# Optimization experiments

Hardware: AMD Instinct MI355X
Metric: run time of the kernel (lower is better)

Reference implementation:

```python
"""One layer of a hybrid decoder trunk with parallel head groups (Hymba-style).

Per layer (pre-RMSNorm everywhere, plain residual adds):
  x = x + 0.5 * SwiGLU_1(RMSNorm(x))                       # macaron half-step FFN (before mixing)
  h = RMSNorm(x)
  [attn_q|attn_k|attn_v|m_q|m_k|m_v|m_o|m_i|m_f] = h @ W_in  # ONE combined input projection
  y_A = differential attention (4 heads, NoPE, causal, 128-query blocks)
  y_B = mLSTM matrix memory (4 heads, causal conv on q/k, exp input gate,
        sigmoid forget gate, max stabiliser, chunkwise-parallel scan)
  x = x + concat(y_A, y_B) @ W_out                         # ONE output projection
  x = x + 0.5 * SwiGLU_2(RMSNorm(x))                       # macaron half-step FFN (after mixing)
out = RMSNorm_final(x)

Inputs: x (BATCH, SEQ, D_MODEL) float32 plus per-layer parameters stacked on a
leading DEPTH axis. Output: (BATCH, SEQ, D_MODEL).
"""
import math
import jax, jax.numpy as jnp
from jax import lax
import numpy as np

D_MODEL = 2048
BATCH = 1
SEQ = 16384
DEPTH = 1

D_MIX = D_MODEL
A_HEADS = 4
A_HEAD_DIM = 128
A_VDIM = 2 * A_HEAD_DIM
A_WIDTH = A_HEADS * A_VDIM
Q_BLOCK = 128
M_HEADS = 4
M_QK_DIM = 128
M_VDIM = 256
M_WIDTH = M_HEADS * M_VDIM
M_CHUNK = 128
CONV_K = 4
GATE_CAP = 15.0
D_FF = 256 * ((8 * D_MODEL // 3 + 255) // 256)
EPS = 1e-6

SPLIT_SIZES = [
    A_HEADS * 2 * A_HEAD_DIM,
    A_HEADS * 2 * A_HEAD_DIM,
    A_WIDTH,
    M_HEADS * M_QK_DIM,
    M_HEADS * M_QK_DIM,
    M_WIDTH,
    M_WIDTH,
    M_HEADS,
    M_HEADS,
]
N_IN = sum(SPLIT_SIZES)


def rmsnorm(x, g):
    x32 = x.astype(jnp.float32)
    y = x32 * lax.rsqrt(jnp.mean(x32 * x32, axis=-1, keepdims=True) + EPS)
    return (y * g.astype(jnp.float32)).astype(x.dtype)


def swiglu(h, w_gate, w_up, w_down):
    return (jax.nn.silu(h @ w_gate) * (h @ w_up)) @ w_down


def diff_attention(q, k, v, lam, head_gain, lam_init):
    B, S = q.shape[0], q.shape[1]
    nb = S // Q_BLOCK
    q = q * (A_HEAD_DIM ** -0.5)
    qb = q.reshape(B, nb, Q_BLOCK, A_HEADS, 2, A_HEAD_DIM).transpose(1, 0, 2, 3, 4, 5)
    kpos = jnp.arange(S)

    def block(args):
        qi, i = args
        s = jnp.einsum('bqhcd,bkhcd->bhcqk', qi, k).astype(jnp.float32)
        qpos = i * Q_BLOCK + jnp.arange(Q_BLOCK)
        mask = kpos[None, :] <= qpos[:, None]
        a = jax.nn.softmax(jnp.where(mask, s, -jnp.inf), axis=-1)
        w = a[:, :, 0] - lam * a[:, :, 1]
        return jnp.einsum('bhqk,bkhe->bqhe', w.astype(v.dtype), v)

    o = lax.map(block, (qb, jnp.arange(nb)))
    o = o.transpose(1, 0, 2, 3, 4).reshape(B, S, A_HEADS, A_VDIM)
    o = rmsnorm(o, head_gain) * (1.0 - lam_init)
    return o.reshape(B, S, A_WIDTH)


def causal_dwconv(x, w, b):
    y = lax.conv_general_dilated(
        x, w.astype(x.dtype), window_strides=(1,), padding=[(CONV_K - 1, 0)],
        dimension_numbers=('NWC', 'WIO', 'NWC'), feature_group_count=x.shape[-1])
    return y + b.astype(x.dtype)


def mlstm_chunkwise(q, k, v, i_pre, f_pre):
    B, S = q.shape[0], q.shape[1]
    nc = S // M_CHUNK
    L = M_CHUNK
    q = q.astype(jnp.float32) * (M_QK_DIM ** -0.5)
    k = k.astype(jnp.float32)
    v = v.astype(jnp.float32)

    def to_chunks(t):
        return t.reshape(B, nc, L, M_HEADS, t.shape[-1]).transpose(1, 0, 3, 2, 4)

    def gate_chunks(t):
        return t.reshape(B, nc, L, M_HEADS).transpose(1, 0, 3, 2)

    log_f = jax.nn.log_sigmoid(f_pre)
    xs = (to_chunks(q), to_chunks(k), to_chunks(v), gate_chunks(i_pre), gate_chunks(log_f))
    tri = jnp.tril(jnp.ones((L, L), dtype=bool))

    def step(carry, inp):
        C, n, m = carry
        qc, kc, vc, ig, lf = inp
        b = jnp.cumsum(lf, axis=-1)
        d_log = b[..., :, None] - b[..., None, :] + ig[..., None, :]
        d_log = jnp.where(tri, d_log, -jnp.inf)
        inter = b + m[..., None]
        m_t = jnp.maximum(inter, jnp.max(d_log, axis=-1))
        s_w = jnp.einsum('bhtd,bhsd->bhts', qc, kc) * jnp.exp(d_log - m_t[..., None])
        g = jnp.exp(inter - m_t)
        num = g[..., None] * jnp.einsum('bhtd,bhde->bhte', qc, C) + jnp.einsum('bhts,bhse->bhte', s_w, vc)
        den = g * jnp.einsum('bhtd,bhd->bht', qc, n) + jnp.sum(s_w, axis=-1)
        den = jnp.maximum(jnp.abs(den), jnp.exp(-m_t))
        h = num / den[..., None]
        b_last = b[..., -1]
        w_log = b_last[..., None] - b + ig
        m_new = jnp.maximum(b_last + m, jnp.max(w_log, axis=-1))
        ws = jnp.exp(w_log - m_new[..., None])
        g_state = jnp.exp(b_last + m - m_new)
        C_new = g_state[..., None, None] * C + jnp.einsum('bhs,bhsd,bhse->bhde', ws, kc, vc)
        n_new = g_state[..., None] * n + jnp.einsum('bhs,bhsd->bhd', ws, kc)
        return (C_new, n_new, m_new), h

    init = (jnp.zeros((B, M_HEADS, M_QK_DIM, M_VDIM), jnp.float32),
            jnp.zeros((B, M_HEADS, M_QK_DIM), jnp.float32),
            jnp.zeros((B, M_HEADS), jnp.float32))
    _, h = lax.scan(step, init, xs)
    return h.transpose(1, 0, 3, 2, 4).reshape(B, S, M_HEADS, M_VDIM)


def setup_inputs(seed: int = 0) -> dict:
    key = jax.random.key(seed)
    ks = jax.random.split(key, 24)
    f32 = jnp.float32

    def nrm(k, shape, scale):
        return jax.random.normal(k, shape, f32) * scale

    def gain(k, shape):
        return 1.0 + 0.02 * jax.random.normal(k, shape, f32)

    f_bias = jnp.linspace(3.0, 6.0, M_HEADS, dtype=f32)[None, :] + nrm(ks[13], (DEPTH, M_HEADS), 0.1)
    return {
        'x': nrm(ks[0], (BATCH, SEQ, D_MODEL), 1.0),
        'ffn1_norm': gain(ks[1], (DEPTH, D_MODEL)),
        'ffn1_w_gate': nrm(ks[2], (DEPTH, D_MODEL, D_FF), D_MODEL ** -0.5),
        'ffn1_w_up': nrm(ks[3], (DEPTH, D_MODEL, D_FF), D_MODEL ** -0.5),
        'ffn1_w_down': nrm(ks[4], (DEPTH, D_FF, D_MODEL), D_FF ** -0.5),
        'mix_norm': gain(ks[5], (DEPTH, D_MODEL)),
        'w_in': nrm(ks[6], (DEPTH, D_MODEL, N_IN), D_MODEL ** -0.5),
        'lam_q1': nrm(ks[7], (DEPTH, A_HEAD_DIM), 0.1),
        'lam_k1': nrm(ks[8], (DEPTH, A_HEAD_DIM), 0.1),
        'lam_q2': nrm(ks[9], (DEPTH, A_HEAD_DIM), 0.1),
        'lam_k2': nrm(ks[10], (DEPTH, A_HEAD_DIM), 0.1),
        'attn_head_norm': gain(ks[11], (DEPTH, A_HEADS, A_VDIM)),
        'conv_w': nrm(ks[12], (DEPTH, CONV_K, 1, 2 * M_HEADS * M_QK_DIM), CONV_K ** -0.5),
        'conv_b': nrm(ks[14], (DEPTH, 2 * M_HEADS * M_QK_DIM), 0.01),
        'b_igate': nrm(ks[15], (DEPTH, M_HEADS), 0.1),
        'b_fgate': f_bias,
        'mlstm_head_norm': gain(ks[16], (DEPTH, M_HEADS, M_VDIM)),
        'w_out': nrm(ks[17], (DEPTH, D_MIX, D_MODEL), D_MIX ** -0.5),
        'ffn2_norm': gain(ks[18], (DEPTH, D_MODEL)),
        'ffn2_w_gate': nrm(ks[19], (DEPTH, D_MODEL, D_FF), D_MODEL ** -0.5),
        'ffn2_w_up': nrm(ks[20], (DEPTH, D_MODEL, D_FF), D_MODEL ** -0.5),
        'ffn2_w_down': nrm(ks[21], (DEPTH, D_FF, D_MODEL), D_FF ** -0.5),
        'final_norm': gain(ks[22], (D_MODEL,)),
    }


def reference(x, ffn1_norm, ffn1_w_gate, ffn1_w_up, ffn1_w_down, mix_norm, w_in,
              lam_q1, lam_k1, lam_q2, lam_k2, attn_head_norm, conv_w, conv_b,
              b_igate, b_fgate, mlstm_head_norm, w_out, ffn2_norm, ffn2_w_gate,
              ffn2_w_up, ffn2_w_down, final_norm):
    B, S, _ = x.shape
    split_idx = list(np.cumsum(SPLIT_SIZES)[:-1])
    for l in range(DEPTH):
        x = x + 0.5 * swiglu(rmsnorm(x, ffn1_norm[l]), ffn1_w_gate[l], ffn1_w_up[l], ffn1_w_down[l])

        h = rmsnorm(x, mix_norm[l])
        a_q, a_k, a_v, m_q, m_k, m_v, m_o, m_i, m_f = jnp.split(h @ w_in[l], split_idx, axis=-1)

        lam_init = 0.8 - 0.6 * math.exp(-0.3 * l)
        lam = (jnp.exp(jnp.sum(lam_q1[l].astype(jnp.float32) * lam_k1[l].astype(jnp.float32)))
               - jnp.exp(jnp.sum(lam_q2[l].astype(jnp.float32) * lam_k2[l].astype(jnp.float32)))
               + lam_init)
        y_a = diff_attention(
            a_q.reshape(B, S, A_HEADS, 2, A_HEAD_DIM),
            a_k.reshape(B, S, A_HEADS, 2, A_HEAD_DIM),
            a_v.reshape(B, S, A_HEADS, A_VDIM),
            lam, attn_head_norm[l], lam_init)

        qk = jax.nn.silu(causal_dwconv(jnp.concatenate([m_q, m_k], axis=-1), conv_w[l], conv_b[l]))
        mq, mk = jnp.split(qk, 2, axis=-1)
        i_pre = m_i.astype(jnp.float32) + b_igate[l].astype(jnp.float32)
        f_pre = m_f.astype(jnp.float32) + b_fgate[l].astype(jnp.float32)
        i_pre = GATE_CAP * jnp.tanh(i_pre / GATE_CAP)
        f_pre = GATE_CAP * jnp.tanh(f_pre / GATE_CAP)
        hm = mlstm_chunkwise(
            mq.reshape(B, S, M_HEADS, M_QK_DIM),
            mk.reshape(B, S, M_HEADS, M_QK_DIM),
            m_v.reshape(B, S, M_HEADS, M_VDIM),
            i_pre, f_pre)
        hm = rmsnorm(hm, mlstm_head_norm[l]).reshape(B, S, M_WIDTH).astype(x.dtype)
        y_b = hm * jax.nn.sigmoid(m_o)

        x = x + jnp.concatenate([y_a, y_b], axis=-1) @ w_out[l]

        x = x + 0.5 * swiglu(rmsnorm(x, ffn2_norm[l]), ffn2_w_gate[l], ffn2_w_up[l], ffn2_w_down[l])
    return rmsnorm(x, final_norm)
```

## Files before the change

kernel.hip:

```cpp
#include <hip/hip_runtime.h>
#include <hip/hip_bf16.h>
#include <hip/hip_cooperative_groups.h>
#include <cstdio>
#include <cstdint>
namespace cg = cooperative_groups;

#ifndef MK_SPLIT
#define MK_SPLIT 0
#endif

namespace pg8 {
#define PG8_LAS __attribute__((address_space(3)))
typedef unsigned short bf16_t;
typedef short bf16x8 __attribute__((ext_vector_type(8)));
typedef float f32x4 __attribute__((ext_vector_type(4)));
typedef unsigned u32x4 __attribute__((ext_vector_type(4)));
constexpr int BM = 256, BK = 64, HALF = 128, HTB = HALF * BK * 2  , STAGE_BYTES = 8 * HTB, NXCD = 8, WGM = 8;

__host__ __device__ __forceinline__ int lds_byte(int r, int c) { const int st = (r >> 4) * 2 + (c >> 5), rr = r & 15, cc = c & 31, ob = rr * 64 + cc * 2; return st * 1024 + (ob ^ (((ob >> 9) & 1) << 5)); }
__host__ __device__ __forceinline__ void stage_rc(int b, int& R, int& C) { const int st = b / 1024, sb = b % 1024, swz = sb ^ (((sb >> 9) & 1) << 5); R = (st >> 1) * 16 + swz / 64; C = (st & 1) * 32 + (swz % 64) / 2; }
__host__ __device__ __forceinline__ int perm32(int rho) { const int n = rho >> 4, i = rho & 15; return 8 * (i >> 2) + 4 * n + (i & 3); }

struct Unit { int pm, pn; };
struct Gemm { const bf16_t* A; const bf16_t* Bt; int M, N, K; };
// ... 558 lines not shown
constexpr int A4_XS = 4096 + 512;
constexpr int A4_AL = A2_X + 4 * A4_XS;
constexpr int A4_LDS = A4_AL + 8 * 128;
__device__ __forceinline__ void attn4_block(const A2Ref& c, char* lds, const int mk_wave) {
    int lane_ = (int)(__builtin_amdgcn_mbcnt_hi(~0u, __builtin_amdgcn_mbcnt_lo(~0u, 0u)) & 63u); asm volatile("" : "+v"(lane_));
    const int lane = lane_ & 63, wid = mk_wave & 7, tid = wid * 64 + lane, r32 = lane & 31, hi = lane >> 5, rg = wid & 3, vh = wid >> 2;
    char* V_lds = lds + A2_V; char* K_lds = lds + A2_K; char* X = lds + A2_X + rg * A4_XS;
    float* XM = (float*)(X + 4096); float* XL = XM + 64; float* AL = (float*)(lds + A4_AL + wid * 128);
    const int NT = (c.P0 + 127) / 64 + 1;
    const int qlo = c.P0 + rg * 32, qm = qlo + r32 - 4 * hi;
    const int sr = tid >> 4, sc = (tid & 15) * 8, vst0 = v_st(sr, sc), vst1 = v_st(32 + sr, sc), kws = KSWZ(sr, sc * 2);
    const unsigned so = (unsigned)(sr * 128 + sc) * 2u;
    const int vb0 = (int)(uintptr_t)V_lds + vh * SHM_V + v_rd_base(lane);
    bf16x8 qr[8];
#pragma unroll
    for (int d0 = 0; d0 < 8; ++d0) qr[d0] = load8<bf16>(c.Q + (size_t)(rg * 32 + r32) * 128 + d0 * 16 + hi * 8);
    float m_reg = -1e30f, l_reg = 0.f; f32x16 o[4] = {};
    bf16x8 sk0, sk1, sa0, sa1, sb0, sb1;
    constexpr float C2 = 1.4426950408889634f * SCALE;
#define A4_G(base, kb, rows) (*(const bf16x8*)((const char*)((base) + (size_t)((kb) + (rows)) * 128) + so))
#define A4_LOAD(kb) do { sk0 = A4_G(c.K, kb, 0); sk1 = A4_G(c.K, kb, 32); sa0 = A4_G(c.V0, kb, 0); sa1 = A4_G(c.V0, kb, 32); sb0 = A4_G(c.V1, kb, 0); sb1 = A4_G(c.V1, kb, 32); } while (0)
#define A4_WRITE(buf) do { *(bf16x8*)(K_lds + (buf) * SHM_K + kws) = sk0; *(bf16x8*)(K_lds + (buf) * SHM_K + kws + 32 * 256) = sk1; \
        *(bf16x8*)(V_lds + (buf) * 2 * SHM_V + vst0) = sa0; *(bf16x8*)(V_lds + (buf) * 2 * SHM_V + vst1) = sa1; \
        *(bf16x8*)(V_lds + (buf) * 2 * SHM_V + SHM_V + vst0) = sb0; *(bf16x8*)(V_lds + (buf) * 2 * SHM_V + SHM_V + vst1) = sb1; } while (0)
#define A4_VMW() asm volatile("s_waitcnt vmcnt(0)" ::: "memory")
#define A4_PK(P, B_, OUT) do { unsigned a0_ = cvtpk(P[B_+0], P[B_+1]), a1_ = cvtpk(P[B_+2], P[B_+3]), b0_ = cvtpk(P[B_+4], P[B_+5]), b1_ = cvtpk(P[B_+6], P[B_+7]); \
        auto r0_ = __builtin_amdgcn_permlane32_swap(a0_, b0_, false, false); auto r1_ = __builtin_amdgcn_permlane32_swap(a1_, b1_, false, false); \
        u32x4 w_ = {r0_[0], r1_[0], r0_[1], r1_[1]}; OUT = *reinterpret_cast<bf16x8*>(&w_); } while (0)
    A4_LOAD(0); A4_VMW(); A4_WRITE(0); A4_LOAD(64);
    __syncthreads();
#define A4_STEP(t, B) do { \
        f32x16 p = f32x16{}; \
        { const char* kb_[4]; \
          _Pragma("unroll") for (int dd = 0; dd < 4; ++dd) kb_[dd] = K_lds + (B) * SHM_K + vh * (32 * 256) + KSWZ(r32, (dd * 16 + hi * 8) * 2); \
          _Pragma("unroll") for (int d0 = 0; d0 < 8; ++d0) { const bf16x8 b_ = *reinterpret_cast<const bf16x8*>(kb_[d0 & 3] + (d0 >> 2) * 128); p = __builtin_amdgcn_mfma_f32_32x32x16_bf16(b_, qr[d0], p, 0, 0, 0); } } \
        if (64 * (t) + 32 * vh + 31 > qlo) { const int dq_ = qm - 64 * (t) - 32 * vh; \
            _Pragma("unroll") for (int r = 0; r < 16; ++r) { const int cc_ = (r & 3) + 8 * (r >> 2); if ((unsigned)(dq_ - cc_) >= 16384u) p[r] = -__builtin_inff(); } } \
        float pmax_ = p[0]; \
        _Pragma("unroll") for (int r = 1; r < 16; ++r) pmax_ = fmaxf(pmax_, p[r]); \
        { auto rr_ = __builtin_amdgcn_permlane32_swap(__float_as_uint(pmax_), __float_as_uint(pmax_), false, false); pmax_ = fmaxf(__uint_as_float(rr_[0]), __uint_as_float(rr_[1])); } \
        if (hi == 0) XM[vh * 32 + r32] = pmax_; \
        __syncthreads(); \
        if ((t) + 1 < NT) { A4_VMW(); A4_WRITE((B) ^ 1); if ((t) + 2 < NT) A4_LOAD(((t) + 2) * 64); } \
        pmax_ = fmaxf(pmax_, XM[(vh ^ 1) * 32 + r32]); \
        float mn_, alpha_; \
        if (__builtin_expect(__all((pmax_ - m_reg) * SCALE <= THR), 1)) { mn_ = m_reg; alpha_ = 1.f; } \
        else { mn_ = fmaxf(m_reg, pmax_); alpha_ = __builtin_amdgcn_exp2f((m_reg - mn_) * C2); m_reg = mn_; } \
        { const float mnL_ = -mn_ * C2; float ps_ = 0.f; \
          _Pragma("unroll") for (int r = 0; r < 16; ++r) { p[r] = __builtin_amdgcn_exp2f(fmaf(p[r], C2, mnL_)); ps_ += p[r]; } \
          auto rr_ = __builtin_amdgcn_permlane32_swap(__float_as_uint(ps_), __float_as_uint(ps_), false, false); ps_ = __uint_as_float(rr_[0]) + __uint_as_float(rr_[1]); \
          l_reg = l_reg * alpha_ + ps_; } \
        bf16x8 pa0, pa1, pa2, pa3, pm0_, pm1_; \
        A4_PK(p, 0, pm0_); A4_PK(p, 8, pm1_); \
        *(bf16x8*)(X + vh * 2048 + lane * 16) = pm0_; *(bf16x8*)(X + vh * 2048 + 1024 + lane * 16) = pm1_; \
        if (hi == 0) AL[r32] = alpha_; \
        __syncthreads(); \
        { const bf16x8 po0_ = *(const bf16x8*)(X + (vh ^ 1) * 2048 + lane * 16), po1_ = *(const bf16x8*)(X + (vh ^ 1) * 2048 + 1024 + lane * 16); \
          if (vh == 0) { pa0 = pm0_; pa1 = pm1_; pa2 = po0_; pa3 = po1_; } else { pa0 = po0_; pa1 = po1_; pa2 = pm0_; pa3 = pm1_; } } \
        if (__any(alpha_ < 1.f)) { \
            _Pragma("unroll") for (int d_ = 0; d_ < 4; ++d_) _Pragma("unroll") for (int r = 0; r < 16; ++r) o[d_][r] *= AL[crow(r, hi)]; } \
        pv_tile<2 * (B), false>(o, vb0, pa0, pa1, pa2, pa3, true); \
    } while (0)
    for (int t = 0; t < NT; t += 2) { A4_STEP(t, 0); A4_STEP(t + 1, 1); }
    if (hi == 0) XL[vh * 32 + r32] = l_reg;
    __syncthreads();
    float rli[16];
#pragma unroll
    for (int r = 0; r < 16; ++r) rli[r] = __builtin_amdgcn_rcpf(XL[crow(r, hi)] + XL[32 + crow(r, hi)]);
    bf16* Ow = c.O + (size_t)(rg * 32) * LDO + vh * 128;
#pragma unroll
    for (int r = 0; r < 16; ++r) { const int orow = crow(r, hi);
#pragma unroll
        for (int d0 = 0; d0 < 4; ++d0) { const float v = o[d0][r] * rli[r]; const float vn = __shfl_xor(v, 1);
            if ((r32 & 1) == 0) *(unsigned*)(Ow + (size_t)orow * LDO + d0 * 32 + r32) = cvtpk(v, vn); } }
    __syncthreads();
#undef A4_G
#undef A4_LOAD
#undef A4_WRITE
#undef A4_VMW
#undef A4_PK
#undef A4_STEP
}

}

constexpr int S_ = 16384, DM = 2048, FF = 5632, NIN = 6152, NINP = 6144, PLD = 3072;
constexpr int NWAVES = 8, NTHR = 512;
constexpr int C_MQ = 0, C_MK = 512, C_MV = 1024, C_MO = 2048;
constexpr size_t MiB = 1u << 20, KiB = 1u << 10;
constexpr size_t WS_ROWSS1 = 0, WS_ROWSS2 = 64 * KiB, WS_SC = 192 * KiB  , WS_DN = 256 * KiB, WS_GATES = 512 * KiB;
constexpr size_t WS_BAR = 128 * KiB;
constexpr size_t WS_WGU = 1 * MiB, WS_WD = 45 * MiB, WS_WIN = 67 * MiB, WS_WOUT = 92 * MiB;
constexpr size_t WS_XN = 100 * MiB;
constexpr size_t WS_BIG = 164 * MiB;
constexpr size_t WS_Y = 356 * MiB;
constexpr size_t WS_CT = 420 * MiB;
constexpr size_t WS_QC = 452 * MiB, WS_KC = 468 * MiB;
constexpr size_t WS_NST = 484 * MiB;
constexpr size_t WS_GW = 484 * MiB + 512 * KiB;
constexpr size_t WS_END = 485 * MiB;
constexpr int LDS_BYTES = 147456;

#define LAS __attribute__((address_space(3)))
typedef unsigned short bfu;
typedef unsigned v4u __attribute__((ext_vector_type(4)));
typedef unsigned v2u __attribute__((ext_vector_type(2)));
typedef float f32x4 __attribute__((ext_vector_type(4)));
typedef short bf16x8 __attribute__((ext_vector_type(8)));
#define MFMA16(a, b, c) __builtin_amdgcn_mfma_f32_16x16x32_bf16(a, b, c, 0, 0, 0)
#define LDS_WAIT() asm volatile("s_waitcnt lgkmcnt(0)" ::: "memory")
__device__ __forceinline__ unsigned f2bf(float f) { unsigned u = __builtin_bit_cast(unsigned, f); return (u + 0x7fffu + ((u >> 16) & 1u)) >> 16; }
__device__ __forceinline__ unsigned pk2(float lo, float hi) { return f2bf(lo) | (f2bf(hi) << 16); }
__device__ __forceinline__ float bf2f(unsigned b) { return __builtin_bit_cast(float, b << 16); }
__device__ __forceinline__ int mk_lane() { return (int)(__builtin_amdgcn_mbcnt_hi(~0u, __builtin_amdgcn_mbcnt_lo(~0u, 0u)) & 63u); }
__device__ __forceinline__ float wave_sum(float v) {
#pragma unroll
    for (int o = 1; o < 64; o <<= 1) v += __shfl_xor(v, o);
    return v;
}
__device__ __forceinline__ float silu(float x) { return x / (1.0f + __expf(-x)); }

__device__ __forceinline__ void cvt_item(const float* __restrict__ W, int ldw, int ncols, const float* __restrict__ gain, bfu* WT, int K, int dst_row0, int k0, int n0, LAS float* scr, int lane) {
    const int nq = (lane & 15) * 4, kr = lane >> 4, n = n0 + nq;
#pragma unroll 8
    for (int i = 0; i < 16; ++i) { const int kk = 4 * i + kr; f32x4 v = (f32x4){0.f, 0.f, 0.f, 0.f};
        if (n < ncols) v = *(const f32x4*)(W + (size_t)(k0 + kk) * ldw + n);
        if (gain) v = v * gain[k0 + kk];
        LAS float* d = scr + kk * 65 + nq; d[0] = v[0]; d[1] = v[1]; d[2] = v[2]; d[3] = v[3]; }
    LDS_WAIT(); asm volatile("" ::: "memory");
    const int c = lane & 7;
#pragma unroll
    for (int j = 0; j < 8; ++j) { const int nn = (lane >> 3) + 8 * j; const LAS float* s = scr + (8 * c) * 65 + nn;
        v4u o; o.x = pk2(s[0 * 65], s[1 * 65]); o.y = pk2(s[2 * 65], s[3 * 65]); o.z = pk2(s[4 * 65], s[5 * 65]); o.w = pk2(s[6 * 65], s[7 * 65]);
        *(v4u*)(WT + (size_t)(dst_row0 + nn) * K + k0 + 8 * c) = o; }
    LDS_WAIT(); asm volatile("" ::: "memory");
}
__device__ __forceinline__ void cvt_ffn_item(int it, const float* wg, const float* wu, const float* wd, const float* gain, bfu* Wgu, bfu* Wd, LAS float* scr, int lane) {
    if (it < 2 * 2816) { const int up = it >= 2816; const int r = up ? it - 2816 : it; const int kb = r / 88, nb = r % 88, n0 = nb * 64;
        cvt_item(up ? wu : wg, FF, FF, gain, Wgu, DM, 256 * (n0 >> 7) + (n0 & 127) + (up ? 128 : 0), kb * 64, n0, scr, lane); }
    else { const int r = it - 2 * 2816; const int kb = r / 32, nb = r % 32; cvt_item(wd, DM, DM, nullptr, Wd, FF, nb * 64, kb * 64, nb * 64, scr, lane); }
}

constexpr int GWP = 4112;
__device__ __forceinline__ void gates_rows(LAS unsigned char* lds, const bfu* __restrict__ XB, const float* __restrict__ rowss, const float* __restrict__ b_i, const float* __restrict__ b_f, float* GATES, int rb, int wave, int lane) {
    const int fr = lane & 15, fq = lane >> 4, rg = wave & 3, kh = wave >> 2;
    const LAS unsigned char* wl = lds + 16384;
    const bfu* xp = XB + (size_t)(rb * 64 + rg * 16 + fr) * DM + kh * 1024 + 8 * fq;
    f32x4 acc = (f32x4){0.f, 0.f, 0.f, 0.f};
    for (int k0 = 0; k0 < 32; k0 += 16) {
        bf16x8 xa[16];
#pragma unroll
        for (int ks = 0; ks < 16; ++ks) xa[ks] = *(const bf16x8*)(xp + (k0 + ks) * 32);
#pragma unroll
        for (int ks = 0; ks < 16; ++ks) { const bf16x8 wb = *(const LAS bf16x8*)(wl + fr * GWP + (kh * 1024 + (k0 + ks) * 32 + 8 * fq) * 2); acc = MFMA16(xa[ks], wb, acc); }
    }
    LAS f32x4* red = (LAS f32x4*)lds;
    if (kh == 1) red[rg * 64 + lane] = acc;
    __syncthreads();
    if (kh == 0 && fr < 8) {
        const f32x4 o = red[rg * 64 + lane]; const float bias = fr < 4 ? b_i[fr] : b_f[fr - 4];
#pragma unroll
        for (int j = 0; j < 4; ++j) { const int row = rb * 64 + rg * 16 + 4 * fq + j;
            const float pre = (acc[j] + o[j]) / sqrtf(rowss[row] * (1.0f / DM) + 1e-6f) + bias; const float capped = 15.0f * tanhf(pre * (1.0f / 15.0f));
            GATES[(size_t)row * 8 + fr] = fr < 4 ? capped : -log1pf(expf(-capped)); }
    }
    __syncthreads();
// ... 216 lines not shown
    for (int j = 0; j < 4; ++j) { const int t = 16 * wid + 4 * fq + j; g4[j] = fa[256 + t]; den[j] = fmaxf(fabsf(g4[j] * fa[512 + t] + rsum[j]), fa[384 + t]); }
#pragma unroll
    for (int nt = 0; nt < 16; ++nt)
#pragma unroll
        for (int j = 0; j < 4; ++j) num[nt][j] *= g4[j];
    __syncthreads();
#pragma unroll
    for (int nt = 0; nt < 8; ++nt)
#pragma unroll
        for (int j = 0; j < 4; ++j) *(LAS unsigned short*)(Ks + (16 * wid + 4 * fq + j) * MP + (16 * nt + fr) * 2) = (unsigned short)f2bf(sa[nt][j]);
    for (int task = tid; task < 4096; task += NTHR) {
        const int sidx = task & 127, e0 = (task >> 7) * 8;
        const v4u v = *(const v4u*)(PROJ + (size_t)(row0 + sidx) * PLD + C_MV + h * 256 + e0);
        LAS unsigned short* d = (LAS unsigned short*)(BUF + e0 * MP + sidx * 2);
        d[0 * (MP / 2)] = (unsigned short)(v.x & 0xffffu); d[1 * (MP / 2)] = (unsigned short)(v.x >> 16); d[2 * (MP / 2)] = (unsigned short)(v.y & 0xffffu); d[3 * (MP / 2)] = (unsigned short)(v.y >> 16);
        d[4 * (MP / 2)] = (unsigned short)(v.z & 0xffffu); d[5 * (MP / 2)] = (unsigned short)(v.z >> 16); d[6 * (MP / 2)] = (unsigned short)(v.w & 0xffffu); d[7 * (MP / 2)] = (unsigned short)(v.w >> 16);
    }
    __syncthreads();
#pragma unroll
    for (int ks = 0; ks < 4; ++ks) { const bf16x8 pa = *(const LAS bf16x8*)(Ks + (16 * wid + fr) * MP + (32 * ks + 8 * fq) * 2);
#pragma unroll
        for (int nt = 0; nt < 16; ++nt) { const bf16x8 b = *(const LAS bf16x8*)(BUF + (16 * nt + fr) * MP + (32 * ks + 8 * fq) * 2); num[nt] = MFMA16(pa, b, num[nt]); if ((nt & 3) == 3) __builtin_amdgcn_sched_barrier(0); } }
    float ssq[4];
#pragma unroll
    for (int j = 0; j < 4; ++j) { const float rd = 1.0f / den[j]; float s = 0.f;
#pragma unroll
        for (int nt = 0; nt < 16; ++nt) { const float v = num[nt][j] * rd; num[nt][j] = v; s += v * v; }
        s += __shfl_xor(s, 1); s += __shfl_xor(s, 2); s += __shfl_xor(s, 4); s += __shfl_xor(s, 8); ssq[j] = 1.0f / sqrtf(s * (1.0f / 256.0f) + 1e-6f); }
    __syncthreads();
    LAS float* HS = (LAS float*)(lds + 4096);
#pragma unroll
    for (int nt = 0; nt < 16; ++nt)
#pragma unroll
        for (int j = 0; j < 4; ++j) HS[(16 * wid + 4 * fq + j) * 260 + 16 * nt + fr] = num[nt][j] * ssq[j];
    __syncthreads();
    for (int task = tid; task < 4096; task += NTHR) {
        const int r = task >> 5, c8 = (task & 31) * 8; const size_t row = (size_t)(row0 + r);
        const f32x4 h0 = *(const LAS f32x4*)(HS + r * 260 + c8), h1 = *(const LAS f32x4*)(HS + r * 260 + c8 + 4);
        const f32x4 g0 = *(const f32x4*)(hgain + h * 256 + c8), g1 = *(const f32x4*)(hgain + h * 256 + c8 + 4);
        const v4u mo = *(const v4u*)(PROJ + row * PLD + C_MO + h * 256 + c8);
        v4u o;
        o.x = pk2(h0[0] * g0[0] / (1.0f + __expf(-bf2f(mo.x & 0xffffu))), h0[1] * g0[1] / (1.0f + __expf(-bf2f(mo.x >> 16))));
        o.y = pk2(h0[2] * g0[2] / (1.0f + __expf(-bf2f(mo.y & 0xffffu))), h0[3] * g0[3] / (1.0f + __expf(-bf2f(mo.y >> 16))));
        o.z = pk2(h1[0] * g1[0] / (1.0f + __expf(-bf2f(mo.z & 0xffffu))), h1[1] * g1[1] / (1.0f + __expf(-bf2f(mo.z >> 16))));
        o.w = pk2(h1[2] * g1[2] / (1.0f + __expf(-bf2f(mo.w & 0xffffu))), h1[3] * g1[3] / (1.0f + __expf(-bf2f(mo.w >> 16))));
        *(v4u*)(Y + row * DM + 1024 + h * 256 + c8) = o;
    }
    __syncthreads();
}

__device__ __forceinline__ att::BlockRef<att::bf16, att::bf16> att_ref(int i, int pass, const bfu* PROJ, bfu* OATT) {
    int ph, x;
    if (gridDim.x == 256) { ph = ((i >> 8) & 1) * 8 + (blockIdx.x & 7); x = blockIdx.x >> 3; }
    else { ph = (i >> 5) & 15; x = i & 31; }
    const int qb = pass ? 63 - x : x, h = ph >> 2, c = (ph >> 1) & 1, vh = ph & 1;
    att::BlockRef<att::bf16, att::bf16> r;
    constexpr size_t MSZ = (size_t)16384 * 128;
    r.Q = (const att::bf16*)(PROJ + (size_t)(2 * h + c) * MSZ + (size_t)qb * 256 * 128);
    r.K = (const att::bf16*)(PROJ + (size_t)(8 + 2 * h + c) * MSZ);
    r.V = (const att::bf16*)(PROJ + (size_t)(16 + 2 * h + vh) * MSZ);
    r.O = (att::bf16*)(OATT + (size_t)qb * 256 * 2048 + h * 512 + c * 256 + vh * 128);
    r.P0 = qb * 256;
    return r;
}
__device__ __forceinline__ void attn_phase(char* lds, const bfu* PROJ, bfu* OATT, const int TOTAL, const int mk_wave) {
    using namespace att;
    int i = blockIdx.x; if (i >= TOTAL) return;
    int pass = 0;
    BlockRef<bf16, bf16> cur = att_ref(i, 0, PROJ, OATT);
    Seam<bf16> S;
    causal_swa_prime<bf16, bf16>(cur, S_, lds, S, mk_wave);
    for (;;) {
        const bool more_pass = pass == 0, more_item = i + (int)gridDim.x < TOTAL, last = !more_pass && !more_item;
        int in_ = i, passn = pass + 1;
        if (!more_pass) { passn = 0; in_ = more_item ? i + (int)gridDim.x : i; }
        const BlockRef<bf16, bf16> nxt = last ? cur : att_ref(in_, passn, PROJ, OATT);
        causal_swa_block<bf16, bf16>(cur, nxt, S_, S_, lds, S, mk_wave);
        if (last) break;
        cur = nxt; i = in_; pass = passn;
    }
}

#ifndef ATTN2
#define ATTN2 3
#endif
__device__ __forceinline__ att::A2Ref att2_ref(int i, int pass, const bfu* PROJ, bfu* OATT) {
    int hc, x;
    if (gridDim.x == 256) { hc = blockIdx.x & 7; x = ((i >> 8) & 1) * 32 + (blockIdx.x >> 3); }
    else { hc = (i >> 6) & 7; x = i & 63; }
    const int qb = pass ? 127 - x : x, h = hc >> 1, c = hc & 1;
    constexpr size_t MSZ = (size_t)16384 * 128;
    att::A2Ref r;
    r.Q = (const att::bf16*)(PROJ + (size_t)(2 * h + c) * MSZ + (size_t)qb * 128 * 128);
    r.K = (const att::bf16*)(PROJ + (size_t)(8 + 2 * h + c) * MSZ);
    r.V0 = (const att::bf16*)(PROJ + (size_t)(16 + 2 * h) * MSZ); r.V1 = (const att::bf16*)(PROJ + (size_t)(16 + 2 * h + 1) * MSZ);
    r.O = (att::bf16*)(OATT + (size_t)qb * 128 * 2048 + h * 512 + c * 256);
    r.P0 = qb * 128;
    return r;
}
__device__ __forceinline__ void attn2_phase(char* lds, const bfu* PROJ, bfu* OATT, const int TOTAL, const int mk_wave) {
    for (int i = blockIdx.x; i < TOTAL; i += gridDim.x)
        for (int pass = 0; pass < 2; ++pass) { const att::A2Ref r = att2_ref(i, pass, PROJ, OATT); if (ATTN2 == 3) att::attn4_block(r, lds, mk_wave); else if (ATTN2 == 2) att::attn3_block(r, lds, mk_wave); else att::attn2_block(r, lds, mk_wave); }
}

__global__ void __launch_bounds__(NTHR, 2) mega_fwd(Args args) {
    extern __shared__ __attribute__((aligned(16))) unsigned char lds_raw[];
    LAS unsigned char* lds = (LAS unsigned char*)lds_raw;
    const int wave = __builtin_amdgcn_readfirstlane((int)threadIdx.x >> 6);
    const int G = gridDim.x, gw = blockIdx.x * NWAVES + wave, NGW = G * NWAVES;
#define AS4 __attribute__((address_space(4)))
#define PH_BEGIN int koff_ = 0; asm volatile("" : "+s"(koff_)); const AS4 char* kp_ = (const AS4 char*)__builtin_amdgcn_kernarg_segment_ptr() + koff_; \
    unsigned char* ws = *(unsigned char* const AS4*)(kp_ + 192); float* out = *(float* const AS4*)(kp_ + 184); (void)out; (void)ws; const int lane = mk_lane(), tid = wave * 64 + lane; (void)tid; (void)lane;
#define KIN(i) (*(const float* const AS4*)(kp_ + 8 * (i)))
#define Wgu ((bfu*)(ws + WS_WGU))
#define Wd ((bfu*)(ws + WS_WD))
#define Win ((bfu*)(ws + WS_WIN))
#define Wout ((bfu*)(ws + WS_WOUT))
#define XN ((bfu*)(ws + WS_XN))
#define BIG ((bfu*)(ws + WS_BIG))
#define Y ((bfu*)(ws + WS_Y))
#define CT ((bfu*)(ws + WS_CT))
#define QC ((bfu*)(ws + WS_QC))
#define KC ((bfu*)(ws + WS_KC))
#define NST ((float*)(ws + WS_NST))
#define rowss1 ((float*)(ws + WS_ROWSS1))
#define rowss2 ((float*)(ws + WS_ROWSS2))
#define SC ((float*)(ws + WS_SC))
#define DN ((float*)(ws + WS_DN))
#define GATES ((float*)(ws + WS_GATES))
#define DELTA ((float*)(ws + WS_XN))
#define OATT ((bfu*)(ws + WS_XN))
#define PROJM (BIG + (size_t)24 * 16384 * 128)
    const int lo = args.ph_lo, hi = args.ph_hi;
    if (hi - lo > 1) {
        if (wave == 0 && mk_lane() == 0) { volatile LAS unsigned* st = (volatile LAS unsigned*)(lds + LDS_BYTES - 64); st[0] = 0u; st[1] = 0u;
            (void)xb_add(&((unsigned*)(args.ws + WS_BAR))[XB_XCNT(xb_xcc_id())], 1u); }
        __syncthreads();
    }
#ifndef PHMASK
#define PHMASK 0xfff
#endif
#define IN(k) (((PHMASK >> (k)) & 1) && lo <= (k) && (k) < hi)
#ifndef PROBE_MASK
#define PROBE_MASK 0
#endif
#define NREP(k) (((PROBE_MASK >> (k)) & 1) ? 2 : 1)
#define STAGGER_DELAY(N) do { const int sn_ = (int)((blockIdx.x >> 3) & 3) * (N); for (int sd_ = 0; sd_ < sn_; ++sd_) __builtin_amdgcn_s_sleep(85); } while (0)
#define SYNC(k) do { if (IN(k) && IN((k) + 1)) { if (lo < 0) cg::this_grid().sync();     \
        { int kb_ = 0; asm volatile("" : "+s"(kb_)); unsigned char* wsb_ = *(unsigned char* const AS4*)((const AS4 char*)__builtin_amdgcn_kernarg_segment_ptr() + kb_ + 192); \
               xcd_barrier((unsigned*)(wsb_ + WS_BAR), (volatile LAS unsigned*)(lds + LDS_BYTES - 64), wave == 0 && mk_lane() == 0); \
               if ((PROBE_MASK >> 14) & 1) xcd_barrier((unsigned*)(wsb_ + WS_BAR), (volatile LAS unsigned*)(lds + LDS_BYTES - 64), wave == 0 && mk_lane() == 0); } } } while (0)

    if (IN(0)) for (int rep_ = 0; rep_ < NREP(0); ++rep_) { PH_BEGIN
        const float* x = KIN(0);
        LAS float* scr = (LAS float*)(lds + wave * 16640);
        constexpr int I_FFN = 3 * 2816, I_IN = 32 * 96, I_OUT = 32 * 32;
        for (int it = gw; it < I_FFN + I_IN + I_OUT; it += NGW) {
            if (it < I_FFN) cvt_ffn_item(it, KIN(2), KIN(3), KIN(4), KIN(1), Wgu, Wd, scr, lane);
            else if (it < I_FFN + I_IN) { const int r = it - I_FFN, kb = r / 96, nb = r % 96; cvt_item(KIN(6), NIN, NIN, KIN(5), Win, DM, nb * 64, kb * 64, nb * 64, scr, lane); }
            else { const int r = it - I_FFN - I_IN, kb = r / 32, nb = r % 32; cvt_item(KIN(17), DM, DM, nullptr, Wout, DM, nb * 64, kb * 64, nb * 64, scr, lane); }
        }
        for (int m = gw; m < S_; m += NGW) {
            const f32x4* xr = (const f32x4*)(x + (size_t)m * DM) + lane; f32x4 v[8]; float s = 0.f;
#pragma unroll
            for (int j = 0; j < 8; ++j) { v[j] = xr[64 * j]; s += (v[j][0] * v[j][0] + v[j][1] * v[j][1]) + (v[j][2] * v[j][2] + v[j][3] * v[j][3]); }
            const float rs = 1.0f / sqrtf(wave_sum(s) * (1.0f / DM) + 1e-6f);
            v2u* o8 = (v2u*)(XN + (size_t)m * DM) + lane;
#pragma unroll
            for (int j = 0; j < 8; ++j) { v2u w; w.x = pk2(v[j][0] * rs, v[j][1] * rs); w.y = pk2(v[j][2] * rs, v[j][3] * rs); o8[64 * j] = w; }
        }
        for (int i = blockIdx.x * NTHR + tid; i < 2 * S_; i += G * NTHR) rowss1[i] = 0.f;
        for (int k = blockIdx.x * NTHR + tid; k < DM + 8; k += G * NTHR) {
            unsigned char* gwp = ws + WS_GW; f32x4 w0 = (f32x4){0.f, 0.f, 0.f, 0.f}, w1 = w0;
            if (k < DM) { const float gk = KIN(5)[k]; w0 = *(const f32x4*)(KIN(6) + (size_t)k * NIN + 6144) * gk; w1 = *(const f32x4*)(KIN(6) + (size_t)k * NIN + 6148) * gk; }
#pragma unroll
            for (int j = 0; j < 4; ++j) { *(unsigned short*)(gwp + j * GWP + k * 2) = (unsigned short)f2bf(w0[j]); *(unsigned short*)(gwp + (4 + j) * GWP + k * 2) = (unsigned short)f2bf(w1[j]);
                *(unsigned short*)(gwp + (8 + j) * GWP + k * 2) = 0; *(unsigned short*)(gwp + (12 + j) * GWP + k * 2) = 0; }
        }
    }
    SYNC(0);
    if (IN(1)) { PH_BEGIN
        pg8::Gemm g{XN, Wgu, S_, 2 * FF, DM}; pg8::StaticOrder So; So.init(S_, 2 * FF, G, (int)blockIdx.x);
        pg8::EpiSwiGLU E{BIG, FF, nullptr, 0.f};
        STAGGER_DELAY(1); for (int rep_ = 0; rep_ < NREP(1); ++rep_) pg8::gemm_phase<pg8::EpiSwiGLU, pg8::StaticOrder, true, true>(lds, g, So, E, wave);
    }
// ... 116 lines not shown
```

Baseline: 4.101 ms.

## Add software-pipelined attention block overlapping next QK with current PV

Adds an attn5_block variant and makes it the default. It issues the QK^T MFMAs for tile t+1 before the PV MFMAs of tile t, and splits the row max and softmax into separate stages with a cross-wave max exchange through LDS. The aim is to hide softmax and exp latency behind matrix work. It also skips rescaling O unless some alpha is below 1, at the cost of more barriers and live registers per step.

Result: no change. 4.032 ms (-1.7%).

```diff
diff --git a/kernel.hip b/kernel.hip
--- a/kernel.hip
+++ b/kernel.hip
@@ -664,6 +664,101 @@
 #undef A4_STEP
 }
 
+__device__ __forceinline__ void attn5_block(const A2Ref& c, char* lds, const int mk_wave) {
+    int lane_ = (int)(__builtin_amdgcn_mbcnt_hi(~0u, __builtin_amdgcn_mbcnt_lo(~0u, 0u)) & 63u); asm volatile("" : "+v"(lane_));
+    const int lane = lane_ & 63, wid = mk_wave & 7, tid = wid * 64 + lane, r32 = lane & 31, hi = lane >> 5, rg = wid & 3, vh = wid >> 2;
+    char* V_lds = lds + A2_V; char* K_lds = lds + A2_K; char* X = lds + A2_X + rg * A4_XS;
+    float* XM = (float*)(X + 4096); float* XL = XM + 64; float* AL = (float*)(lds + A4_AL + wid * 128);
+    const int NT = (c.P0 + 127) / 64 + 1;
+    const int qlo = c.P0 + rg * 32, qm = qlo + r32 - 4 * hi;
+    const int sr = tid >> 4, sc = (tid & 15) * 8, vst0 = v_st(sr, sc), vst1 = v_st(32 + sr, sc), kws = KSWZ(sr, sc * 2);
+    const unsigned so = (unsigned)(sr * 128 + sc) * 2u;
+    const int vb0 = (int)(uintptr_t)V_lds + vh * SHM_V + v_rd_base(lane);
+    bf16x8 qr[8];
+#pragma unroll
+    for (int d0 = 0; d0 < 8; ++d0) qr[d0] = load8<bf16>(c.Q + (size_t)(rg * 32 + r32) * 128 + d0 * 16 + hi * 8);
+    float m_reg = -1e30f, l_reg = 0.f; f32x16 o[4] = {};
+    bf16x8 sk0, sk1, sa0, sa1, sb0, sb1;
+    constexpr float C2 = 1.4426950408889634f * SCALE;
+#define A4_G(base, kb, rows) (*(const bf16x8*)((const char*)((base) + (size_t)((kb) + (rows)) * 128) + so))
+#define A4_LOAD(kb) do { sk0 = A4_G(c.K, kb, 0); sk1 = A4_G(c.K, kb, 32); sa0 = A4_G(c.V0, kb, 0); sa1 = A4_G(c.V0, kb, 32); sb0 = A4_G(c.V1, kb, 0); sb1 = A4_G(c.V1, kb, 32); } while (0)
+#define A4_WRITE(buf) do { *(bf16x8*)(K_lds + (buf) * SHM_K + kws) = sk0; *(bf16x8*)(K_lds + (buf) * SHM_K + kws + 32 * 256) = sk1; \
+        *(bf16x8*)(V_lds + (buf) * 2 * SHM_V + vst0) = sa0; *(bf16x8*)(V_lds + (buf) * 2 * SHM_V + vst1) = sa1; \
+        *(bf16x8*)(V_lds + (buf) * 2 * SHM_V + SHM_V + vst0) = sb0; *(bf16x8*)(V_lds + (buf) * 2 * SHM_V + SHM_V + vst1) = sb1; } while (0)
+#define A4_VMW() asm volatile("s_waitcnt vmcnt(0)" ::: "memory")
+#define A4_PK(P, B_, OUT) do { unsigned a0_ = cvtpk(P[B_+0], P[B_+1]), a1_ = cvtpk(P[B_+2], P[B_+3]), b0_ = cvtpk(P[B_+4], P[B_+5]), b1_ = cvtpk(P[B_+6], P[B_+7]); \
+        auto r0_ = __builtin_amdgcn_permlane32_swap(a0_, b0_, false, false); auto r1_ = __builtin_amdgcn_permlane32_swap(a1_, b1_, false, false); \
+        u32x4 w_ = {r0_[0], r1_[0], r0_[1], r1_[1]}; OUT = *reinterpret_cast<bf16x8*>(&w_); } while (0)
+#define A5_QK(T, KB) do { p = f32x16{}; \
+        { const char* kb_[4]; \
+          _Pragma("unroll") for (int dd = 0; dd < 4; ++dd) kb_[dd] = K_lds + (KB) * SHM_K + vh * (32 * 256) + KSWZ(r32, (dd * 16 + hi * 8) * 2); \
+          _Pragma("unroll") for (int d0 = 0; d0 < 8; ++d0) { const bf16x8 b_ = *reinterpret_cast<const bf16x8*>(kb_[d0 & 3] + (d0 >> 2) * 128); p = __builtin_amdgcn_mfma_f32_32x32x16_bf16(b_, qr[d0], p, 0, 0, 0); } } } while (0)
+#define A5_MAX(T) do { \
+        if (64 * (T) + 32 * vh + 31 > qlo) { const int dq_ = qm - 64 * (T) - 32 * vh; \
+            _Pragma("unroll") for (int r = 0; r < 16; ++r) { const int cc_ = (r & 3) + 8 * (r >> 2); if ((unsigned)(dq_ - cc_) >= 16384u) p[r] = -__builtin_inff(); } } \
+        pmax_ = p[0]; \
+        _Pragma("unroll") for (int r = 1; r < 16; ++r) pmax_ = fmaxf(pmax_, p[r]); \
+        { auto rr_ = __builtin_amdgcn_permlane32_swap(__float_as_uint(pmax_), __float_as_uint(pmax_), false, false); pmax_ = fmaxf(__uint_as_float(rr_[0]), __uint_as_float(rr_[1])); } \
+        if (hi == 0) XM[vh * 32 + r32] = pmax_; } while (0)
+#define A5_SOFTMAX() do { \
+        pmax_ = fmaxf(pmax_, XM[(vh ^ 1) * 32 + r32]); \
+        float mn_; \
+        if (__builtin_expect(__all((pmax_ - m_reg) * SCALE <= THR), 1)) { mn_ = m_reg; alpha_ = 1.f; } \
+        else { mn_ = fmaxf(m_reg, pmax_); alpha_ = __builtin_amdgcn_exp2f((m_reg - mn_) * C2); m_reg = mn_; } \
+        { const float mnL_ = -mn_ * C2; float ps_ = 0.f; \
+          _Pragma("unroll") for (int r = 0; r < 16; ++r) { p[r] = __builtin_amdgcn_exp2f(fmaf(p[r], C2, mnL_)); ps_ += p[r]; } \
+          auto rr_ = __builtin_amdgcn_permlane32_swap(__float_as_uint(ps_), __float_as_uint(ps_), false, false); ps_ = __uint_as_float(rr_[0]) + __uint_as_float(rr_[1]); \
+          l_reg = l_reg * alpha_ + ps_; } \
+        A4_PK(p, 0, pm0_); A4_PK(p, 8, pm1_); \
+        *(bf16x8*)(X + vh * 2048 + lane * 16) = pm0_; *(bf16x8*)(X + vh * 2048 + 1024 + lane * 16) = pm1_; \
+        if (hi == 0) AL[r32] = alpha_; } while (0)
+    f32x16 p; float pmax_, alpha_ = 1.f; bf16x8 pm0_, pm1_;
+    A4_LOAD(0); A4_VMW(); A4_WRITE(0); A4_LOAD(64); A4_VMW(); A4_WRITE(1); if (2 < NT) A4_LOAD(128);
+    __syncthreads();
+    A5_QK(0, 0); A5_MAX(0);
+    __syncthreads();
+    A5_SOFTMAX();
+    __syncthreads();
+#define A5_STEP(t, B) do { \
+        bf16x8 pa0, pa1, pa2, pa3; \
+        { const bf16x8 po0_ = *(const bf16x8*)(X + (vh ^ 1) * 2048 + lane * 16), po1_ = *(const bf16x8*)(X + (vh ^ 1) * 2048 + 1024 + lane * 16); \
+          if (vh == 0) { pa0 = pm0_; pa1 = pm1_; pa2 = po0_; pa3 = po1_; } else { pa0 = po0_; pa1 = po1_; pa2 = pm0_; pa3 = pm1_; } } \
+        const bool more1_ = (t) + 1 < NT; \
+        if (more1_) A5_QK((t) + 1, (B) ^ 1); \
+        if (__any(alpha_ < 1.f)) { \
+            _Pragma("unroll") for (int d_ = 0; d_ < 4; ++d_) _Pragma("unroll") for (int r = 0; r < 16; ++r) o[d_][r] *= AL[crow(r, hi)]; } \
+        pv_tile<2 * (B), false>(o, vb0, pa0, pa1, pa2, pa3, true); \
+        if (more1_) { A5_MAX((t) + 1); \
+            __syncthreads(); \
+            if ((t) + 2 < NT) { A4_VMW(); A4_WRITE(B); if ((t) + 3 < NT) A4_LOAD(((t) + 3) * 64); } \
+            A5_SOFTMAX(); \
+            __syncthreads(); } \
+    } while (0)
+    for (int t = 0; t < NT; t += 2) { A5_STEP(t, 0); A5_STEP(t + 1, 1); }
+    __syncthreads();
+    if (hi == 0) XL[vh * 32 + r32] = l_reg;
+    __syncthreads();
+    float rli[16];
+#pragma unroll
+    for (int r = 0; r < 16; ++r) rli[r] = __builtin_amdgcn_rcpf(XL[crow(r, hi)] + XL[32 + crow(r, hi)]);
+    bf16* Ow = c.O + (size_t)(rg * 32) * LDO + vh * 128;
+#pragma unroll
+    for (int r = 0; r < 16; ++r) { const int orow = crow(r, hi);
+#pragma unroll
+        for (int d0 = 0; d0 < 4; ++d0) { const float v = o[d0][r] * rli[r]; const float vn = __shfl_xor(v, 1);
+            if ((r32 & 1) == 0) *(unsigned*)(Ow + (size_t)orow * LDO + d0 * 32 + r32) = cvtpk(v, vn); } }
+    __syncthreads();
+#undef A4_G
+#undef A4_LOAD
+#undef A4_WRITE
+#undef A4_VMW
+#undef A4_PK
+#undef A5_QK
+#undef A5_MAX
+#undef A5_SOFTMAX
+#undef A5_STEP
+}
+
 }
 
 constexpr int S_ = 16384, DM = 2048, FF = 5632, NIN = 6152, NINP = 6144, PLD = 3072;
@@ -1046,7 +1141,7 @@
 }
 
 #ifndef ATTN2
-#define ATTN2 3
+#define ATTN2 4
 #endif
 __device__ __forceinline__ att::A2Ref att2_ref(int i, int pass, const bfu* PROJ, bfu* OATT) {
     int hc, x;
@@ -1064,7 +1159,7 @@
 }
 __device__ __forceinline__ void attn2_phase(char* lds, const bfu* PROJ, bfu* OATT, const int TOTAL, const int mk_wave) {
     for (int i = blockIdx.x; i < TOTAL; i += gridDim.x)
-        for (int pass = 0; pass < 2; ++pass) { const att::A2Ref r = att2_ref(i, pass, PROJ, OATT); if (ATTN2 == 3) att::attn4_block(r, lds, mk_wave); else if (ATTN2 == 2) att::attn3_block(r, lds, mk_wave); else att::attn2_block(r, lds, mk_wave); }
+        for (int pass = 0; pass < 2; ++pass) { const att::A2Ref r = att2_ref(i, pass, PROJ, OATT); if (ATTN2 == 4) att::attn5_block(r, lds, mk_wave); else if (ATTN2 == 3) att::attn4_block(r, lds, mk_wave); else if (ATTN2 == 2) att::attn3_block(r, lds, mk_wave); else att::attn2_block(r, lds, mk_wave); }
 }
 
 __global__ void __launch_bounds__(NTHR, 2) mega_fwd(Args args) {
```
